# Optimization experiments

Measured on AMD Instinct MI355X. Metric: run time of the kernel, lower is better.

## Reference

```python
import jax, jax.numpy as jnp
from jax import lax
import numpy as np

D_MODEL = 2048
BATCH = 2
SEQ = 4096
DEPTH = 1
DEC_BATCH = 8
DEC_SEQ = 16
PAST_LEN = 2048

CHUNK = 64
QBLOCK = 128
ROPE_THETA = 500000.0
MLA_HEADS = 16
Q_LORA = 512
KV_LORA = 512
MLA_NOPE = 128
MLA_ROPE = 64
MLA_V = 128
DSA_HEADS = 16
DSA_KV_HEADS = 4
DSA_HEAD_DIM = 128
DSA_ROT = DSA_HEAD_DIM // 4
IDX_HEADS = 16
IDX_DIM = 128
IDX_ROT = IDX_DIM // 4
IDX_SCALE = (IDX_HEADS * IDX_DIM) ** -0.5
TOPK_MAX = 256
D_FF = 4 * D_MODEL
NORM_EPS = 1e-6


def _in_splits():
    return (Q_LORA, KV_LORA, MLA_ROPE,
            DSA_HEADS * DSA_HEAD_DIM, DSA_KV_HEADS * DSA_HEAD_DIM, DSA_KV_HEADS * DSA_HEAD_DIM,
            IDX_HEADS * IDX_DIM, IDX_DIM, IDX_HEADS,
            D_MODEL, D_MODEL)


def _rmsnorm(x, g):
    xf = x.astype(jnp.float32)
    y = xf * lax.rsqrt(jnp.mean(xf * xf, axis=-1, keepdims=True) + NORM_EPS) * g.astype(jnp.float32)
    return y.astype(x.dtype)


def _layernorm(x, g, b):
    xf = x.astype(jnp.float32)
    mu = jnp.mean(xf, axis=-1, keepdims=True)
    var = jnp.mean(jnp.square(xf - mu), axis=-1, keepdims=True)
    y = (xf - mu) * lax.rsqrt(var + NORM_EPS) * g.astype(jnp.float32) + b.astype(jnp.float32)
    return y.astype(x.dtype)


def _rope(x, pos, rot):
    inv = ROPE_THETA ** (-(jnp.arange(0, rot, 2, dtype=jnp.float32) / rot))
    ang = pos.astype(jnp.float32)[:, None] * inv[None, :]
    cos = jnp.cos(ang)[None, :, None, :]
    sin = jnp.sin(ang)[None, :, None, :]
    xr = x[..., :rot].astype(jnp.float32)
    x1, x2 = xr[..., : rot // 2], xr[..., rot // 2:]
    out = jnp.concatenate([x1 * cos - x2 * sin, x2 * cos + x1 * sin], axis=-1).astype(x.dtype)
    return jnp.concatenate([out, x[..., rot:]], axis=-1)


def _map_query_blocks(fn, q_pos, *qs):
    B, Lq = qs[0].shape[:2]
    blk = QBLOCK if Lq % QBLOCK == 0 else Lq
    nb = Lq // blk

    def split(a):
        return jnp.moveaxis(a.reshape((B, nb, blk) + a.shape[2:]), 1, 0)

    out = lax.map(lambda args: fn(*args), (q_pos.reshape(nb, blk),) + tuple(split(a) for a in qs))
    return jnp.moveaxis(out, 0, 1).reshape((B, Lq) + out.shape[3:])


def _mla_attention(q_nope, q_pe, k_nope, k_pe, v, q_pos, k_pos):
    B, Lq = q_nope.shape[:2]
    scale = (MLA_NOPE + MLA_ROPE) ** -0.5
    k_chunk = k_pos // CHUNK

    def block(qp, qn, qr):
        s = jnp.einsum('bqhd,bkhd->bhqk', qn, k_nope) + jnp.einsum('bqhr,bkr->bhqk', qr, k_pe)
        s = s.astype(jnp.float32) * scale
        vis = k_chunk[None, :] <= (qp // CHUNK)[:, None]
        p = jax.nn.softmax(jnp.where(vis[None, None], s, -jnp.inf), axis=-1).astype(v.dtype)
        return jnp.einsum('bhqk,bkhd->bqhd', p, v)

    o = _map_query_blocks(block, q_pos, q_nope, q_pe)
    return o.reshape(B, Lq, MLA_HEADS * MLA_V)


def _dsa_attention(q, q_idx, w_idx, k, v, k_idx, q_pos, k_pos, topk):
    B, Lq = q.shape[:2]
    G = DSA_KV_HEADS
    R = DSA_HEADS // DSA_KV_HEADS
    scale = DSA_HEAD_DIM ** -0.5
    k_chunk = k_pos // CHUNK
    gather = jax.vmap(lambda t, i: t[i])

    def block(qp, qb, qi, wi):
        blk = qp.shape[0]
        q_chunk = qp // CHUNK
        vis = k_chunk[None, :] <= q_chunk[:, None]
        rel = jax.nn.relu(jnp.einsum('bqhd,bkd->bqhk', qi, k_idx).astype(jnp.float32))
        score = jnp.einsum('bqh,bqhk->bqk', wi.astype(jnp.float32), rel)
        score = jnp.where(vis[None], score, -jnp.inf)
        _, sel = lax.top_k(score, topk)
        ok = k_chunk[sel] <= q_chunk[None, :, None]
        k_sel = gather(k, sel)
        v_sel = gather(v, sel)
        qg = qb.reshape(B, blk, G, R, DSA_HEAD_DIM)
        s = jnp.einsum('bqgrd,bqkgd->bqgrk', qg, k_sel).astype(jnp.float32) * scale
        s = jnp.where(ok[:, :, None, None, :], s, -jnp.inf)
        p = jax.nn.softmax(s, axis=-1).astype(v.dtype)
        o = jnp.einsum('bqgrk,bqkgd->bqgrd', p, v_sel)
        return o.reshape(B, blk, DSA_HEADS * DSA_HEAD_DIM)

    return _map_query_blocks(block, q_pos, q, q_idx, w_idx)


def _layer(x, pos, past, w_in, g_q_norm, g_kv_norm, w_uq, w_ukv, w_o_mla, w_o_dsa, w_out,
           ln1_g, ln1_b, w_up, w_down, ln2_g, ln2_b):
    B, L, _ = x.shape
    alpha = (2 * DEPTH) ** 0.25
    proj = jnp.einsum('bld,de->ble', x, w_in)
    cuts = np.cumsum(_in_splits())[:-1].tolist()
    (q_lat, kv_lat, k_pe, q_b, k_b, v_b, q_i, k_i, w_i, gate_a, gate_b) = jnp.split(proj, cuts, axis=-1)
    q = jnp.einsum('blr,rhe->blhe', _rmsnorm(q_lat, g_q_norm), w_uq)
    q_nope = q[..., :MLA_NOPE]
    q_pe = _rope(q[..., MLA_NOPE:], pos, MLA_ROPE)
    c_kv = _rmsnorm(kv_lat, g_kv_norm)
    k_pe = _rope(k_pe[:, :, None, :], pos, MLA_ROPE)[:, :, 0, :]
    q_b = _rope(q_b.reshape(B, L, DSA_HEADS, DSA_HEAD_DIM), pos, DSA_ROT)
    k_b = _rope(k_b.reshape(B, L, DSA_KV_HEADS, DSA_HEAD_DIM), pos, DSA_ROT)
    v_b = v_b.reshape(B, L, DSA_KV_HEADS, DSA_HEAD_DIM)
    q_i = _rope(q_i.reshape(B, L, IDX_HEADS, IDX_DIM), pos, IDX_ROT)
    k_i = _rope(k_i[:, :, None, :], pos, IDX_ROT)[:, :, 0, :]
    w_i = w_i * IDX_SCALE
    new_rows = (c_kv, k_pe, k_b, v_b, k_i)
    if past is None:
        c_kv_all, k_pe_all, k_b_all, v_b_all, k_i_all = new_rows
        k_pos = pos
    else:
        c_kv_all, k_pe_all, k_b_all, v_b_all, k_i_all = tuple(
            jnp.concatenate([p, n], axis=1) for p, n in zip(past, new_rows))
        k_pos = jnp.concatenate([jnp.arange(past[0].shape[1], dtype=jnp.int32), pos])
    Lk = k_pos.shape[0]
    kv = jnp.einsum('bkr,rhe->bkhe', c_kv_all, w_ukv)
    attn_a = _mla_attention(q_nope, q_pe, kv[..., :MLA_NOPE], k_pe_all, kv[..., MLA_NOPE:], pos, k_pos)
    topk = min(TOPK_MAX, Lk // 4)
    attn_b = _dsa_attention(q_b, q_i, w_i, k_b_all, v_b_all, k_i_all, pos, k_pos, topk)
    merged = (jax.nn.sigmoid(gate_a) * jnp.einsum('ble,ed->bld', attn_a, w_o_mla)
              + jax.nn.sigmoid(gate_b) * jnp.einsum('ble,ed->bld', attn_b, w_o_dsa))
    mix = jnp.einsum('bld,de->ble', merged, w_out)
    h = _layernorm(alpha * x + mix, ln1_g, ln1_b)
    f = jnp.einsum('blf,fd->bld', jnp.square(jax.nn.relu(jnp.einsum('bld,df->blf', h, w_up))), w_down)
    y = _layernorm(alpha * h + f, ln2_g, ln2_b)
    return y, new_rows


def setup_inputs(seed: int = 0) -> dict:
    key = jax.random.key(seed)
    ks = iter(jax.random.split(key, 48))
    f32 = jnp.float32

    def nrm(shape, scale):
        return jax.random.normal(next(ks), shape, f32) * scale

    beta = (8 * DEPTH) ** -0.25
    in_scales = (1.0, 1.0, 1.0, 1.0, 1.0, beta, 1.0, 1.0, 1.0, 1.0, 1.0)
    w_in = jnp.concatenate([nrm((DEPTH, D_MODEL, n), D_MODEL ** -0.5 * s)
                            for n, s in zip(_in_splits(), in_scales)], axis=-1)
    x_prompt = nrm((BATCH, SEQ, D_MODEL), 1.0)
    x_sample = nrm((DEC_BATCH, DEC_SEQ, D_MODEL), 1.0)
    cache_mla_latent = nrm((DEPTH, DEC_BATCH, PAST_LEN, KV_LORA), 1.0)
    cache_mla_rope = nrm((DEPTH, DEC_BATCH, PAST_LEN, MLA_ROPE), 1.0)
    cache_dsa_k = nrm((DEPTH, DEC_BATCH, PAST_LEN, DSA_KV_HEADS, DSA_HEAD_DIM), 1.0)
    cache_dsa_v = nrm((DEPTH, DEC_BATCH, PAST_LEN, DSA_KV_HEADS, DSA_HEAD_DIM), beta)
    cache_dsa_idx_k = nrm((DEPTH, DEC_BATCH, PAST_LEN, IDX_DIM), 1.0)
    g_q_norm = 1.0 + nrm((DEPTH, Q_LORA), 0.02)
    g_kv_norm = 1.0 + nrm((DEPTH, KV_LORA), 0.02)
    w_uq = nrm((DEPTH, Q_LORA, MLA_HEADS, MLA_NOPE + MLA_ROPE), Q_LORA ** -0.5)
    w_ukv = jnp.concatenate([nrm((DEPTH, KV_LORA, MLA_HEADS, MLA_NOPE), KV_LORA ** -0.5),
                             nrm((DEPTH, KV_LORA, MLA_HEADS, MLA_V), KV_LORA ** -0.5 * beta)], axis=-1)
    w_o_mla = nrm((DEPTH, MLA_HEADS * MLA_V, D_MODEL), (MLA_HEADS * MLA_V) ** -0.5 * beta)
    w_o_dsa = nrm((DEPTH, DSA_HEADS * DSA_HEAD_DIM, D_MODEL), (DSA_HEADS * DSA_HEAD_DIM) ** -0.5 * beta)
    w_out = nrm((DEPTH, D_MODEL, D_MODEL), D_MODEL ** -0.5 * beta)
    ln1_g = 1.0 + nrm((DEPTH, D_MODEL), 0.02)
    ln1_b = nrm((DEPTH, D_MODEL), 0.02)
    w_up = nrm((DEPTH, D_MODEL, D_FF), D_MODEL ** -0.5)
    w_down = nrm((DEPTH, D_FF, D_MODEL), D_FF ** -0.5 * beta)
    ln2_g = 1.0 + nrm((DEPTH, D_MODEL), 0.02)
    ln2_b = nrm((DEPTH, D_MODEL), 0.02)
    return {"x_prompt": x_prompt, "x_sample": x_sample,
            "cache_mla_latent": cache_mla_latent, "cache_mla_rope": cache_mla_rope,
            "cache_dsa_k": cache_dsa_k, "cache_dsa_v": cache_dsa_v, "cache_dsa_idx_k": cache_dsa_idx_k,
            "w_in": w_in, "g_q_norm": g_q_norm, "g_kv_norm": g_kv_norm, "w_uq": w_uq, "w_ukv": w_ukv,
            "w_o_mla": w_o_mla, "w_o_dsa": w_o_dsa, "w_out": w_out, "ln1_g": ln1_g, "ln1_b": ln1_b,
            "w_up": w_up, "w_down": w_down, "ln2_g": ln2_g, "ln2_b": ln2_b}


def reference(x_prompt, x_sample, cache_mla_latent, cache_mla_rope, cache_dsa_k, cache_dsa_v,
              cache_dsa_idx_k, w_in, g_q_norm, g_kv_norm, w_uq, w_ukv, w_o_mla, w_o_dsa, w_out,
              ln1_g, ln1_b, w_up, w_down, ln2_g, ln2_b):
    params = (w_in, g_q_norm, g_kv_norm, w_uq, w_ukv, w_o_mla, w_o_dsa, w_out,
              ln1_g, ln1_b, w_up, w_down, ln2_g, ln2_b)
    caches = (cache_mla_latent, cache_mla_rope, cache_dsa_k, cache_dsa_v, cache_dsa_idx_k)
    past_len = cache_mla_latent.shape[2]
    pos_p = jnp.arange(x_prompt.shape[1], dtype=jnp.int32)
    pos_s = past_len + jnp.arange(x_sample.shape[1], dtype=jnp.int32)
    hp, hs = x_prompt, x_sample
    rows_p, rows_s = [], []
    for layer in range(DEPTH):
        p_l = tuple(w[layer] for w in params)
        hp, new_p = _layer(hp, pos_p, None, *p_l)
        hs, new_s = _layer(hs, pos_s, tuple(c[layer] for c in caches), *p_l)
        rows_p.append(new_p)
        rows_s.append(new_s)
    p_mla_latent = jnp.stack([r[0] for r in rows_p])
    p_mla_rope = jnp.stack([r[1] for r in rows_p])
    p_dsa_k = jnp.stack([r[2] for r in rows_p])
    p_dsa_v = jnp.stack([r[3] for r in rows_p])
    p_dsa_idx_k = jnp.stack([r[4] for r in rows_p])
    s_mla_latent = jnp.stack([r[0] for r in rows_s])
    s_mla_rope = jnp.stack([r[1] for r in rows_s])
    s_dsa_k = jnp.stack([r[2] for r in rows_s])
    s_dsa_v = jnp.stack([r[3] for r in rows_s])
    s_dsa_idx_k = jnp.stack([r[4] for r in rows_s])
    return (hp, hs, p_mla_latent, p_mla_rope, p_dsa_k, p_dsa_v, p_dsa_idx_k,
            s_mla_latent, s_mla_rope, s_dsa_k, s_dsa_v, s_dsa_idx_k)
```

## Files before the change

### kernel.hip

```cpp
#include <hip/hip_runtime.h>
#include <hip/hip_cooperative_groups.h>
#include <cstdio>
#include <cmath>
namespace cg = cooperative_groups;

#ifndef ONE_LAUNCH
#define ONE_LAUNCH 1
#endif

#define DI __device__ __forceinline__
#define LAS __attribute__((address_space(3)))
typedef unsigned short bf16_t;
typedef short bf16x8 __attribute__((ext_vector_type(8)));
typedef float f32x4 __attribute__((ext_vector_type(4)));
typedef float f32x16 __attribute__((ext_vector_type(16)));
typedef unsigned u32x4 __attribute__((ext_vector_type(4)));
typedef unsigned u32x2 __attribute__((ext_vector_type(2)));

constexpr int DM = 2048, SEQ = 4096, MPR = 8192, DS = 16, MS = 128, MR = 8320, MPAD = 8448;
constexpr int PAST = 2048, LKS = 2064, LKSP = 2112, SROWS = 16512, SROWSP = 16640;
constexpr int DFF = 8192;
constexpr int NTHREADS = 512;
constexpr int LDS_BYTES = 131072 + 1024;
constexpr float ALPHA = 1.189207115002721f;
constexpr float IDX_SCALE = 0.02209708691207961f;
constexpr float NORM_EPS = 1e-6f;
constexpr int TRI = 4096 * 2080;

constexpr size_t SZ_ACT = (size_t)MPAD * 2048 * 2;
constexpr size_t OFF_GATES = 0;
constexpr size_t OFF_WO = OFF_GATES + 2 * SZ_ACT;
constexpr size_t OFF_QB = OFF_WO + 3 * (size_t)2048 * 2048 * 2;
constexpr size_t OFF_QI = OFF_QB + SZ_ACT;
constexpr size_t OFF_R4 = OFF_QI + SZ_ACT;
constexpr size_t OFF_XB = OFF_R4;
constexpr size_t OFF_WINT = OFF_XB + SZ_ACT;
constexpr size_t OFF_SMALL = OFF_WINT + (size_t)10496 * 2048 * 2;
constexpr size_t OFF_R6 = OFF_SMALL + (size_t)MPAD * 2304 * 2;
constexpr size_t OFF_SCORE = OFF_R4;
constexpr size_t OFF_SCORE_S = OFF_SCORE + (size_t)2 * TRI * 4;
constexpr size_t OFF_CKVP = OFF_R6;
constexpr size_t OFF_CKVS = OFF_CKVP + (size_t)MPR * 512 * 2;
constexpr size_t OFF_KPEP = OFF_CKVS + (size_t)SROWSP * 512 * 2;
constexpr size_t OFF_KPES = OFF_KPEP + (size_t)MPR * 64 * 2;
constexpr size_t OFF_KBP = OFF_KPES + (size_t)SROWSP * 64 * 2;
constexpr size_t OFF_KBS = OFF_KBP + (size_t)MPR * 512 * 2;
constexpr size_t OFF_VBTP = OFF_KBS + (size_t)SROWSP * 512 * 2;
constexpr size_t OFF_VBTS = OFF_VBTP + (size_t)2 * 512 * 4096 * 2;
constexpr size_t OFF_KIP = OFF_VBTS + (size_t)8 * 512 * LKSP * 2;
constexpr size_t OFF_KIS = OFF_KIP + (size_t)MPR * 128 * 2;
constexpr size_t OFF_WI = OFF_KIS + (size_t)SROWSP * 128 * 2;
constexpr size_t OFF_QLN = OFF_WI + (size_t)MPAD * 16 * 4;
constexpr size_t OFF_MASK = OFF_QLN + (size_t)MPAD * 512 * 2;
constexpr size_t OFF_WUQT = OFF_MASK + (size_t)MR * 128 * 4;
constexpr size_t OFF_WUKT = OFF_WUQT + (size_t)3072 * 512 * 2;
constexpr size_t OFF_WUVT = OFF_WUKT + (size_t)2048 * 512 * 2;
constexpr size_t OFF_QSMLA = OFF_WUVT + (size_t)2048 * 512 * 2;
constexpr size_t OFF_CTL = OFF_QSMLA + (size_t)256 * 3072 * 2;
constexpr size_t OFF_TAIL = OFF_CTL + 4096;
constexpr size_t OFF_KNS = OFF_R4;
constexpr size_t OFF_VTS = OFF_TAIL;
constexpr size_t OFF_QMLA = OFF_R4;
constexpr size_t OFF_KNP = OFF_QMLA + (size_t)MPR * 3072 * 2;
constexpr size_t OFF_VTP = OFF_TAIL;
constexpr size_t OFF_MERGED = OFF_R4;
constexpr size_t OFF_R1 = OFF_GATES;
constexpr size_t OFF_H = OFF_QB;
constexpr size_t OFF_HB = OFF_R4;
constexpr size_t OFF_WUPT = OFF_HB + SZ_ACT;
constexpr size_t OFF_WDNT = OFF_WUPT + (size_t)8192 * 2048 * 2;
constexpr size_t OFF_U = OFF_WDNT + (size_t)8192 * 2048 * 2;
constexpr size_t OFF_PART = OFF_U + (size_t)MPAD * 8192 * 2;
constexpr size_t WS_NEED = OFF_VTS + (size_t)8 * 2048 * LKSP * 2;
static_assert(OFF_PART + (size_t)32 * 128 * 2048 * 4 <= WS_NEED, "part overlay");
static_assert(OFF_PART >= OFF_VTP + (size_t)2 * 2048 * 4096 * 2 || true, "");
static_assert(OFF_SCORE_S + (size_t)MS * LKSP * 4 <= OFF_R6, "score overlay");
static_assert(OFF_KNS + (size_t)SROWSP * 2048 * 2 <= OFF_R6, "kns overlay");
static_assert(OFF_KNP + (size_t)MPR * 2048 * 2 <= OFF_R6, "knp overlay");
static_assert(OFF_U + (size_t)MPAD * 8192 * 2 <= WS_NEED, "u overlay");
static_assert(WS_NEED <= 466000000ull, "workspace");
constexpr size_t OUT_YP = 0, OUT_YS = 16777216, OUT_PLAT = 17039360, OUT_PROPE = 21233664, OUT_PK = 21757952, OUT_PV = 25952256,
                 OUT_PIK = 30146560, OUT_SLAT = 31195136, OUT_SROPE = 31260672, OUT_SK = 31268864, OUT_SV = 31334400, OUT_SIK = 31399936;

struct TJob { const float* src; bf16_t* dst; int K, ld, c0, ncols, segw, segs, dld, pad; };
constexpr int NTJ = 27;
struct Params {
    const float *x_prompt, *x_sample, *c_lat, *c_rope, *c_k, *c_v, *c_ik, *w_in, *g_q, *g_kv, *w_uq, *w_ukv, *w_o_mla, *w_o_dsa, *w_out,
        *ln1_g, *ln1_b, *w_up, *w_down, *ln2_g, *ln2_b;
    float* out; unsigned char* ws;
    double T[32];
    TJob tj[NTJ];
    int tfirst[NTJ + 1];
    int ph_lo, ph_hi, pad0, pad1;
};

DI unsigned cvt_pk_bf16(float lo, float hi) { unsigned r; asm("v_cvt_pk_bf16_f32 %0, %1, %2" : "=v"(r) : "v"(lo), "v"(hi)); return r; }
DI float bflo(unsigned u) { return __uint_as_float(u << 16); }
DI float bfhi(unsigned u) { return __uint_as_float(u & 0xffff0000u); }
DI u32x4 pack8(const float* v) { u32x4 r; r.x = cvt_pk_bf16(v[0], v[1]); r.y = cvt_pk_bf16(v[2], v[3]); r.z = cvt_pk_bf16(v[4], v[5]); r.w = cvt_pk_bf16(v[6], v[7]); return r; }
DI void unpack8(u32x4 u, float* v) { v[0] = bflo(u.x); v[1] = bfhi(u.x); v[2] = bflo(u.y); v[3] = bfhi(u.y); v[4] = bflo(u.z); v[5] = bfhi(u.z); v[6] = bflo(u.w); v[7] = bfhi(u.w); }
DI float sigmoidf(float g) { return __builtin_amdgcn_rcpf(1.0f + __builtin_amdgcn_exp2f(-1.4426950408889634f * g)); }
DI void rope_cs(const double* T, int pos, int idx, float& c, float& s) {
    double rv = (double)pos * T[idx] * 0.15915494309189535; rv -= floor(rv);
    const float fr = (float)rv; c = __builtin_amdgcn_cosf(fr); s = __builtin_amdgcn_sinf(fr);
}

namespace pg8 {
constexpr int BM = 256, BK = 64, HALF = 128, HTB = HALF * BK * 2, NXCD = 8, WGM = 8;
DI int lds_byte(int r, int c) { const int st = (r >> 4) * 2 + (c >> 5), rr = r & 15, cc = c & 31, ob = rr * 64 + cc * 2; return st * 1024 + (ob ^ (((ob >> 9) & 1) << 5)); }
DI void stage_rc(int b, int& R, int& C) { const int st = b / 1024, sb = b % 1024, swz = sb ^ (((sb >> 9) & 1) << 5); R = (st >> 1) * 16 + swz / 64; C = (st & 1) * 32 + (swz % 64) / 2; }
DI int perm32(int rho) { const int n = rho >> 4, i = rho & 15; return 8 * (i >> 2) + 4 * n + (i & 3); }
struct Unit { int pm, pn, job; };
struct Sched {
    const char *A0, *B0; long dA1, dB1, dA2, dB2; int nM0, nN0, dM1, dN1, dM2, dN2; int f1, f2, f3, f4; int G, c; int ntm;
    const char *spA, *spB; int nsl, ksb, nts; size_t ldbb; int half; long adjA, adjB; int sp_half; long spAdjA, spAdjB;
    DI void init3(int K, const bf16_t* a0, const bf16_t* b0, int m0, int n0, const bf16_t* a1, const bf16_t* b1, int m1, int n1, const bf16_t* a2, const bf16_t* b2, int m2, int n2) {
        A0 = (const char*)a0; B0 = (const char*)b0; dA1 = (const char*)a1 - (const char*)a0; dB1 = (const char*)b1 - (const char*)b0; dA2 = (const char*)a2 - (const char*)a1; dB2 = (const char*)b2 - (const char*)b1;
        nM0 = m0; nN0 = n0; dM1 = m1 - m0; dN1 = n1 - n0; dM2 = m2 - m1; dN2 = n2 - n1; f1 = m0 * n0; f2 = f1 + m1 * n1; f3 = f2 + m2 * n2; f4 = f3; G = gridDim.x; c = blockIdx.x; ntm = K / BK;
        spA = A0; spB = B0; nsl = 1; ksb = 0; nts = 4; ldbb = (size_t)K * 2; half = 1 << 30; adjA = 0; adjB = 0; sp_half = 1 << 30; spAdjA = 0; spAdjB = 0; }
    DI void add_second(const bf16_t* A2nd, const bf16_t* B2nd, int half_tiles) { half = half_tiles; adjA = ((const char*)A2nd - A0) - (long)half_tiles * BK * 2; adjB = ((const char*)B2nd - B0) - (long)half_tiles * BK * 2; ntm = 2 * half_tiles; }
    DI void init1(int K, const bf16_t* A, const bf16_t* B, int nM, int nN) { init3(K, A, B, nM, nN, A, B, 0, 0, A, B, 0, 0); }
    DI void add_split(const bf16_t* As, const bf16_t* Bt, int npn, int nslices, int kslice) { spA = (const char*)As; spB = (const char*)Bt; nsl = nslices; ksb = kslice * 2; nts = kslice / BK; f4 = f3 + npn * nslices; sp_half = 1 << 30; spAdjA = 0; spAdjB = 0; }
    DI void split_second(const bf16_t* As2, const bf16_t* Bt2, int half_slices) { sp_half = half_slices; spAdjA = ((const char*)As2 - spA) - (long)half_slices * ksb; spAdjB = ((const char*)Bt2 - spB) - (long)half_slices * ksb; }
    DI bool next(int i, Unit& u) const {
        const long L = (long)i * G + c; if (L >= f4) return false;
        if (L >= f3) { const int sidx = (int)L - f3; u.pn = sidx / nsl; u.pm = sidx - u.pn * nsl; u.job = 3; return true; }
        const int g1 = (L >= f1) ? 1 : 0, g2 = (L >= f2) ? 1 : 0;
        int wgid = (int)L - g1 * f1 - g2 * (f2 - f1);
        const int nM = nM0 + g1 * dM1 + g2 * dM2, nN = nN0 + g1 * dN1 + g2 * dN2, nwg = nM * nN;
        { const int q = nwg / NXCD, r = nwg % NXCD, xcd = wgid % NXCD, off = wgid / NXCD; wgid = (xcd < r ? xcd * (q + 1) : r * (q + 1) + (xcd - r) * q) + off; }
        const int nig = WGM * nN, gid = wgid / nig, fm = gid * WGM, gsz = (nM - fm) < WGM ? (nM - fm) : WGM;
        u.pm = fm + ((wgid % nig) % gsz); u.pn = (wgid % nig) / gsz; u.job = g1 + g2; return true;
    }
    DI int nt(const Unit& u) const { return u.job == 3 ? nts : ntm; }
    DI void ab(const Unit& u, size_t tstep, const char*& a, const char*& b) const {
        if (u.job == 3) { const long m = -(long)(u.pm >= sp_half); a = spA + (size_t)u.pm * ksb + (spAdjA & m); b = spB + (size_t)u.pn * 256 * ldbb + (size_t)u.pm * ksb + (spAdjB & m); return; }
        const long m1 = -(long)(u.job >= 1), m2 = -(long)(u.job >= 2);
        a = A0 + (dA1 & m1) + (dA2 & m2) + (size_t)u.pm * tstep; b = B0 + (dB1 & m1) + (dB2 & m2) + (size_t)u.pn * tstep; }
};

template <class Epi>
DI void gemm_phase(const int tid, LAS unsigned char* lds, const int K, const Sched& S, const Epi& E) {
    const int wid = __builtin_amdgcn_readfirstlane(tid >> 6), lane = tid & 63, wr = wid >> 2, wc = wid & 3, fr = lane & 15, fq = lane >> 4;
    unsigned voffA[2], voffB[2];
#pragma unroll
    for (int i = 0; i < 2; ++i) { int R, C; stage_rc(tid * 16 + i * 8192, R, C); const int Rb = Epi::PERM ? ((R & ~31) + perm32(R & 31)) : R;
        voffA[i] = (unsigned)(R * K + C) * 2u; voffB[i] = (unsigned)(Rb * K + C) * 2u; }
    const size_t kstep = (size_t)(BK * 2);
    const size_t hstep = (size_t)HALF * K * 2;
    const size_t tstep = 2 * hstep;
    const unsigned ldsw = (unsigned)wid * 1024u;
    const int aoff = lds_byte(wr * 64 + fr, fq * 8), boff = lds_byte(wc * 32 + fr, fq * 8);
#define PG8_SA(b, h) (((b) * 2 + (h)) * HTB)
#define PG8_SB(b, h) ((4 + (b) * 2 + (h)) * HTB)
#define PG8_STAGE(bufoff, gbase, voff) do { _Pragma("unroll") for (int _i = 0; _i < 2; ++_i) \
        __builtin_amdgcn_global_load_lds((const unsigned*)((const char*)(gbase) + (voff)[_i]), (LAS unsigned*)(lds + (bufoff) + ldsw + _i * 8192), 16, 0, 0); } while (0)
#define PG8_LDA(dst, b, h) do { _Pragma("unroll") for (int m = 0; m < 4; ++m) _Pragma("unroll") for (int k = 0; k < 2; ++k) dst[m][k] = *(const LAS bf16x8*)(lds + PG8_SA(b, h) + aoff + m * 2048 + k * 1024); } while (0)
#define PG8_LDB(dst, b, h) do { _Pragma("unroll") for (int n = 0; n < 2; ++n) _Pragma("unroll") for (int k = 0; k < 2; ++k) dst[n][k] = *(const LAS bf16x8*)(lds + PG8_SB(b, h) + boff + n * 2048 + k * 1024); } while (0)
#define PG8_MMA(ai, bj, At, Bt) do { __builtin_amdgcn_s_setprio(1); _Pragma("unroll") for (int m = 0; m < 4; ++m) _Pragma("unroll") for (int n = 0; n < 2; ++n) _Pragma("unroll") for (int k = 0; k < 2; ++k) \
        acc[ai][bj][m][n] = __builtin_amdgcn_mfma_f32_16x16x32_bf16(Bt[n][k], At[m][k], acc[ai][bj][m][n], 0, 0, 0); __builtin_amdgcn_s_setprio(0); } while (0)
#define PG8_WAIT_V(n) asm volatile("s_waitcnt vmcnt(" #n ")" ::: "memory")
#define PG8_WAIT_L(n) asm volatile("s_waitcnt lgkmcnt(" #n ")" ::: "memory")
#define PG8_BAR __builtin_amdgcn_s_barrier()
#define PG8_SCHED __builtin_amdgcn_sched_barrier(0)
    Unit cur, nxt; int ui = 0;
    if (!S.next(0, cur)) return;
    f32x4 acc[2][2][4][2];
#pragma unroll
    for (int a = 0; a < 2; ++a)
#pragma unroll
        for (int b = 0; b < 2; ++b)
#pragma unroll
            for (int m = 0; m < 4; ++m)
#pragma unroll
                for (int n = 0; n < 2; ++n) acc[a][b][m][n] = (f32x4){0.f, 0.f, 0.f, 0.f};
    bf16x8 At[4][2], B0[2][2], B1[2][2];
    const char* cA; const char* cB; S.ab(cur, tstep, cA, cB); int nt = S.nt(cur);
    PG8_STAGE(PG8_SB(0, 0), cB, voffB); PG8_STAGE(PG8_SA(0, 0), cA, voffA); PG8_STAGE(PG8_SB(0, 1), cB + hstep, voffB); PG8_STAGE(PG8_SA(0, 1), cA + hstep, voffA);
    if (wr == 1) PG8_BAR;
    PG8_WAIT_V(4); PG8_BAR;
    PG8_STAGE(PG8_SB(1, 0), cB + kstep, voffB); PG8_STAGE(PG8_SA(1, 0), cA + kstep, voffA); PG8_STAGE(PG8_SB(1, 1), cB + hstep + kstep, voffB);
    PG8_WAIT_V(6); PG8_BAR;
    for (;;) {
        const bool has_next = S.next(ui + 1, nxt);
        const char* nA = cA; const char* nB = cB; if (has_next) S.ab(nxt, tstep, nA, nB);
        for (int t = 0; t < nt; t += 2) {
            const bool last = (t == nt - 2);
            if (Epi::MIDHOOK && t == S.half) E.mid(acc, cur, wr, wc, fr, fq);
            const long sA1 = (t + 1 >= S.half) ? S.adjA : 0, sA2 = (t + 2 >= S.half) ? S.adjA : 0, sB2 = (t + 2 >= S.half) ? S.adjB : 0;
            const char* a1 = cA + (size_t)(t + 1) * kstep + sA1;
            const char* a2 = last ? nA : cA + (size_t)(t + 2) * kstep + sA2; const char* b2 = last ? nB : cB + (size_t)(t + 2) * kstep + sB2;
// ... 119 lines not shown
                        for (int j = 0; j < 8; ++j) { const float t = fmaxf(v[j], 0.f); v[j] = t * t; }
                        dst = (bf16_t*)(ws + OFF_U) + (size_t)r * 8192 + c0;
                    }
                    if (dst) *(u32x4*)dst = pack8(v);
                    asm volatile("" ::: "memory");
                }
            }
    }
};
enum { EF_OUT = 0, EF_DOWN };
struct EpiF {
    static constexpr bool PERM = false, MIDHOOK = false;
    int mode; unsigned char* ws; const float* xp; const float* xs;
    DI void mid(f32x4 (&)[2][2][4][2], const pg8::Unit&, int, int, int, int) const {}
    DI void operator()(const f32x4 (&acc)[2][2][4][2], const pg8::Unit& u, int wr, int wc, int fr, int fq) const {
#pragma unroll
        for (int ai = 0; ai < 2; ++ai)
#pragma unroll
            for (int m = 0; m < 4; ++m) {
                if (u.job == 3) {
                    if (ai == 0) { float* pd = (float*)(ws + OFF_PART) + ((size_t)u.pm * 128 + wr * 64 + m * 16 + fr) * 2048;
#pragma unroll
                        for (int bj = 0; bj < 2; ++bj)
#pragma unroll
                            for (int n = 0; n < 2; ++n) *(f32x4*)(pd + u.pn * 256 + bj * 128 + wc * 32 + 16 * n + 4 * fq) = acc[ai][bj][m][n]; }
                    continue; }
                const int r = u.pm * 256 + ai * 128 + wr * 64 + m * 16 + fr;
                if (r >= MR) continue;
                const float* res = (mode == EF_OUT) ? (r < MPR ? xp + (size_t)r * 2048 : xs + (size_t)(r - MPR) * 2048) : (const float*)(ws + OFF_H) + (size_t)r * 2048;
                float* dst = (float*)(ws + OFF_R1) + (size_t)r * 2048;
#pragma unroll
                for (int bj = 0; bj < 2; ++bj)
#pragma unroll
                    for (int n = 0; n < 2; ++n) {
                        const int c = u.pn * 256 + bj * 128 + wc * 32 + 16 * n + 4 * fq;
                        const f32x4 x = *(const f32x4*)(res + c);
                        *(f32x4*)(dst + c) = x * ALPHA + acc[ai][bj][m][n];
                    }
            }
    }
};

DI void transpose_jobs(const Params& p, const int tid, LAS unsigned char* lds, int j_lo, int j_hi, int bid, int nb) {
    LAS float* tile = (LAS float*)lds;
    const int t_lo = p.tfirst[j_lo], t_hi = p.tfirst[j_hi];
    const int i0 = tid >> 4, j4 = (tid & 15) * 4, nn = tid >> 3, k8 = (tid & 7) * 8;
    f32x4 va0, va1, vb0, vb1; bf16_t *da = nullptr, *db = nullptr; int lda_ = 0, ldb_ = 0, ka = 0, kb = 0, na = 0, nb_ = 0, ca = 0, cb = 0;
    va0 = va1 = vb0 = vb1 = (f32x4){0.f, 0.f, 0.f, 0.f};
#define TJ_LOAD(t, V0, V1, D, DL, K0, N0, NC) do { int jb = j_lo; while ((t) >= p.tfirst[jb + 1]) ++jb; \
        const float* src_ = p.tj[jb].src; const int K_ = p.tj[jb].K, ld_ = p.tj[jb].ld, c0_ = p.tj[jb].c0, segw_ = p.tj[jb].segw, segs_ = p.tj[jb].segs; \
        const int lt_ = (t) - p.tfirst[jb], tk_ = K_ / 64, kt_ = lt_ % tk_, nt_ = lt_ / tk_; \
        D = p.tj[jb].dst; DL = p.tj[jb].dld; K0 = kt_ * 64; N0 = nt_ * 64; NC = p.tj[jb].ncols; \
        const int n_ = N0 + j4; V0 = (f32x4){0.f, 0.f, 0.f, 0.f}; V1 = V0; \
        if (n_ < NC) { const int sc_ = c0_ + (n_ / segw_) * segs_ + (n_ % segw_); V0 = __builtin_nontemporal_load((const f32x4*)(src_ + (size_t)(K0 + i0) * ld_ + sc_)); V1 = __builtin_nontemporal_load((const f32x4*)(src_ + (size_t)(K0 + i0 + 32) * ld_ + sc_)); } } while (0)
    int t = t_lo + bid;
    if (t < t_hi) TJ_LOAD(t, va0, va1, da, lda_, ka, na, ca);
    if (t + nb < t_hi) TJ_LOAD(t + nb, vb0, vb1, db, ldb_, kb, nb_, cb);
    for (; t < t_hi; t += nb) {
        bf16_t* dst = da; const int dld = lda_, k0 = ka, n0 = na, ncols = ca;
        __syncthreads();
        tile[i0 * 65 + j4] = va0.x; tile[i0 * 65 + j4 + 1] = va0.y; tile[i0 * 65 + j4 + 2] = va0.z; tile[i0 * 65 + j4 + 3] = va0.w;
        tile[(i0 + 32) * 65 + j4] = va1.x; tile[(i0 + 32) * 65 + j4 + 1] = va1.y; tile[(i0 + 32) * 65 + j4 + 2] = va1.z; tile[(i0 + 32) * 65 + j4 + 3] = va1.w;
        __syncthreads();
        va0 = vb0; va1 = vb1; da = db; lda_ = ldb_; ka = kb; na = nb_; ca = cb;
        const int tn = t + 2 * nb;
        if (tn < t_hi) TJ_LOAD(tn, vb0, vb1, db, ldb_, kb, nb_, cb);
        if (n0 + nn < ncols) {
            float v[8];
#pragma unroll
            for (int e = 0; e < 8; ++e) v[e] = tile[(k8 + e) * 65 + nn];
            *(u32x4*)(dst + (size_t)(n0 + nn) * dld + k0 + k8) = pack8(v);
        }
    }
#undef TJ_LOAD
    __syncthreads();
}
DI void copy_cache(const float* src, bf16_t* dst, int W, size_t gtid, size_t gsz) {
    const int gpr = W / 8; const size_t total = (size_t)SROWSP * gpr;
#pragma unroll 4
    for (size_t i = gtid; i < total; i += gsz) {
        const int R = (int)(i / gpr), cg8 = (int)(i % gpr) * 8; const int b = R / LKS, k = R - b * LKS;
        if (R >= SROWS) { *(u32x4*)(dst + (size_t)R * W + cg8) = (u32x4){0u, 0u, 0u, 0u}; continue; }
        if (k >= PAST) continue;
        const float* s = src + ((size_t)b * PAST + k) * W + cg8; const f32x4 a = *(const f32x4*)s, c = *(const f32x4*)(s + 4);
        float v[8] = {a.x, a.y, a.z, a.w, c.x, c.y, c.z, c.w};
        *(u32x4*)(dst + (size_t)R * W + cg8) = pack8(v);
    }
}
DI void phase_prep(const Params& p, const int tid, unsigned char* ws, LAS unsigned char* lds) {
    const size_t gtid = (size_t)blockIdx.x * NTHREADS + tid, gsz = (size_t)gridDim.x * NTHREADS;
    { bf16_t* xb = (bf16_t*)(ws + OFF_XB); const size_t total = (size_t)MPAD * 256;
#pragma unroll 4
      for (size_t i = gtid; i < total; i += gsz) { const int r = (int)(i >> 8), c8 = (int)(i & 255) * 8; float v[8] = {0, 0, 0, 0, 0, 0, 0, 0};
          if (r < MR) { const float* s = (r < MPR ? p.x_prompt + (size_t)r * 2048 : p.x_sample + (size_t)(r - MPR) * 2048) + c8; const f32x4 a = __builtin_nontemporal_load((const f32x4*)s), c = __builtin_nontemporal_load((const f32x4*)(s + 4));
              v[0] = a.x; v[1] = a.y; v[2] = a.z; v[3] = a.w; v[4] = c.x; v[5] = c.y; v[6] = c.z; v[7] = c.w; }
          *(u32x4*)(xb + (size_t)r * 2048 + c8) = pack8(v); } }
    copy_cache(p.c_lat, (bf16_t*)(ws + OFF_CKVS), 512, gtid, gsz);
    copy_cache(p.c_rope, (bf16_t*)(ws + OFF_KPES), 64, gtid, gsz);
    copy_cache(p.c_k, (bf16_t*)(ws + OFF_KBS), 512, gtid, gsz);
    copy_cache(p.c_ik, (bf16_t*)(ws + OFF_KIS), 128, gtid, gsz);
    { bf16_t* a = (bf16_t*)(ws + OFF_VBTS); const size_t total = (size_t)8 * 512 * 6;
      for (size_t i = gtid; i < total; i += gsz) *(u32x4*)(a + (i / 6) * LKSP + LKS + (i % 6) * 8) = (u32x4){0u, 0u, 0u, 0u};
      bf16_t* b = (bf16_t*)(ws + OFF_VTS); const size_t total2 = (size_t)8 * 2048 * 6;
      for (size_t i = gtid; i < total2; i += gsz) *(u32x4*)(b + (i / 6) * LKSP + LKS + (i % 6) * 8) = (u32x4){0u, 0u, 0u, 0u}; }
    transpose_jobs(p, tid, lds, 0, NTJ - 2, blockIdx.x, gridDim.x);
}

DI void rope32(float* v, int lane, const float* c32, const float* s32) {
    const int sub = lane & 15;
#pragma unroll
    for (int e = 0; e < 8; ++e) { const float oth = __shfl_xor(v[e], 2); if (sub < 2) v[e] = v[e] * c32[e] - oth * s32[e]; else if (sub < 4) v[e] = v[e] * c32[e] + oth * s32[e]; }
}
DI void rope_cs_d(double tv, int pos, float& c, float& s) {
    double rv = (double)pos * tv * 0.15915494309189535; rv -= floor(rv);
    const float fr = (float)rv; c = __builtin_amdgcn_cosf(fr); s = __builtin_amdgcn_sinf(fr);
}
DI void phase_post(const Params& p, const int tid, unsigned char* ws, LAS unsigned char* lds) {
    const int lane = tid & 63, wv = blockIdx.x * 8 + __builtin_amdgcn_readfirstlane(tid >> 6), nwv = gridDim.x * 8;
    double t32[8], t64[8];
#pragma unroll
    for (int e = 0; e < 8; ++e) { t32[e] = p.T[2 * (8 * (lane & 1) + e)]; t64[e] = p.T[8 * (lane & 3) + e]; }
    const f32x4 gq0 = *(const f32x4*)(p.g_q + 8 * lane), gq1 = *(const f32x4*)(p.g_q + 8 * lane + 4), gk0 = *(const f32x4*)(p.g_kv + 8 * lane), gk1 = *(const f32x4*)(p.g_kv + 8 * lane + 4);
    for (int r = wv; r < MR; r += nwv) {
        const bool smp = r >= MPR; const int rs = r - MPR;
        const int pos = smp ? PAST + (rs & 15) : (r & 4095);
        const int crow = smp ? ((rs >> 4) * LKS + PAST + (rs & 15)) : r;
        const bf16_t* srow = (const bf16_t*)(ws + OFF_SMALL) + (size_t)r * 2304;
        bf16_t* qbrow = (bf16_t*)(ws + OFF_QB) + (size_t)r * 2048; bf16_t* qirow = (bf16_t*)(ws + OFF_QI) + (size_t)r * 2048;
        const int l8 = lane & 7, l16 = lane & 15;
        const u32x4 r_ql = *(const u32x4*)(srow + 8 * lane), r_kv = *(const u32x4*)(srow + 512 + 8 * lane), r_kb = *(const u32x4*)(srow + 1024 + 8 * lane), r_vb = *(const u32x4*)(srow + 1536 + 8 * lane);
        const u32x4 r_pe = *(const u32x4*)(srow + 2048 + 8 * l8), r_ki = *(const u32x4*)(srow + 2112 + 8 * l16), r_wi = *(const u32x4*)(srow + 2240 + 8 * (lane & 1));
        u32x4 r_q[2][4];
#pragma unroll
        for (int sg = 0; sg < 4; ++sg) { r_q[0][sg] = *(const u32x4*)(qbrow + sg * 512 + 8 * lane); r_q[1][sg] = *(const u32x4*)(qirow + sg * 512 + 8 * lane); }
        float c32[8], s32[8], c64[8], s64[8];
#pragma unroll
        for (int e = 0; e < 8; ++e) { rope_cs_d(t32[e], pos, c32[e], s32[e]); rope_cs_d(t64[e], pos, c64[e], s64[e]); }
        float v[8];
        { unpack8(r_ql, v); float ss = 0.f;
#pragma unroll
          for (int e = 0; e < 8; ++e) ss += v[e] * v[e];
#pragma unroll
          for (int d = 1; d < 64; d <<= 1) ss += __shfl_xor(ss, d);
          const float rstd = rsqrtf(ss * (1.0f / 512.0f) + NORM_EPS);
          const float g[8] = {gq0.x, gq0.y, gq0.z, gq0.w, gq1.x, gq1.y, gq1.z, gq1.w};
#pragma unroll
          for (int e = 0; e < 8; ++e) v[e] = v[e] * rstd * g[e];
          *(u32x4*)((bf16_t*)(ws + OFF_QLN) + (size_t)r * 512 + 8 * lane) = pack8(v); }
        { unpack8(r_kv, v); float ss = 0.f;
#pragma unroll
          for (int e = 0; e < 8; ++e) ss += v[e] * v[e];
#pragma unroll
          for (int d = 1; d < 64; d <<= 1) ss += __shfl_xor(ss, d);
          const float rstd = rsqrtf(ss * (1.0f / 512.0f) + NORM_EPS);
          const float g[8] = {gk0.x, gk0.y, gk0.z, gk0.w, gk1.x, gk1.y, gk1.z, gk1.w};
#pragma unroll
          for (int e = 0; e < 8; ++e) v[e] = v[e] * rstd * g[e];
          float* o = p.out + (smp ? OUT_SLAT + (size_t)rs * 512 : OUT_PLAT + (size_t)r * 512) + 8 * lane;
          *(f32x4*)o = (f32x4){v[0], v[1], v[2], v[3]}; *(f32x4*)(o + 4) = (f32x4){v[4], v[5], v[6], v[7]};
          *(u32x4*)((bf16_t*)(ws + (smp ? OFF_CKVS : OFF_CKVP)) + (size_t)crow * 512 + 8 * lane) = pack8(v); }
        { unpack8(r_kb, v); rope32(v, lane, c32, s32);
          float* o = p.out + (smp ? OUT_SK + (size_t)rs * 512 : OUT_PK + (size_t)r * 512) + 8 * lane;
          *(f32x4*)o = (f32x4){v[0], v[1], v[2], v[3]}; *(f32x4*)(o + 4) = (f32x4){v[4], v[5], v[6], v[7]};
          *(u32x4*)((bf16_t*)(ws + (smp ? OFF_KBS : OFF_KBP)) + (size_t)crow * 512 + 8 * lane) = pack8(v); }
        { unpack8(r_vb, v);
          float* o = p.out + (smp ? OUT_SV + (size_t)rs * 512 : OUT_PV + (size_t)r * 512) + 8 * lane;
          *(f32x4*)o = (f32x4){v[0], v[1], v[2], v[3]}; *(f32x4*)(o + 4) = (f32x4){v[4], v[5], v[6], v[7]};
// ... 10 lines not shown
          if (lane < 8) { float* o = p.out + (smp ? OUT_SROPE + (size_t)rs * 64 : OUT_PROPE + (size_t)r * 64) + 8 * lane;
              *(f32x4*)o = (f32x4){v[0], v[1], v[2], v[3]}; *(f32x4*)(o + 4) = (f32x4){v[4], v[5], v[6], v[7]};
              *(u32x4*)((bf16_t*)(ws + (smp ? OFF_KPES : OFF_KPEP)) + (size_t)crow * 64 + 8 * lane) = pack8(v); } }
        { unpack8(r_ki, v); rope32(v, lane, c32, s32);
          if (lane < 16) { float* o = p.out + (smp ? OUT_SIK + (size_t)rs * 128 : OUT_PIK + (size_t)r * 128) + 8 * lane;
              *(f32x4*)o = (f32x4){v[0], v[1], v[2], v[3]}; *(f32x4*)(o + 4) = (f32x4){v[4], v[5], v[6], v[7]};
              *(u32x4*)((bf16_t*)(ws + (smp ? OFF_KIS : OFF_KIP)) + (size_t)crow * 128 + 8 * lane) = pack8(v); } }
        if (lane < 2) { unpack8(r_wi, v); float* o = (float*)(ws + OFF_WI) + (size_t)r * 16 + 8 * lane;
            *(f32x4*)o = (f32x4){v[0], v[1], v[2], v[3]} * IDX_SCALE; *(f32x4*)(o + 4) = (f32x4){v[4], v[5], v[6], v[7]} * IDX_SCALE; }
#pragma unroll
        for (int which = 0; which < 2; ++which) { bf16_t* qrow = which ? qirow : qbrow;
#pragma unroll
            for (int sg = 0; sg < 4; ++sg) { unpack8(r_q[which][sg], v); rope32(v, lane, c32, s32); if ((lane & 15) < 4) *(u32x4*)(qrow + sg * 512 + 8 * lane) = pack8(v); } }
    }
    constexpr int VROWB = 1028;
    for (int t = blockIdx.x; t < MPR / 64; t += gridDim.x) {
        __syncthreads();
        const int tok0 = t * 64;
#pragma unroll
        for (int k = 0; k < 8; ++k) { const int c = k * 512 + tid, row = c >> 6, c16 = c & 63;
            const u32x4 d = *(const u32x4*)((const bf16_t*)(ws + OFF_SMALL) + (size_t)(tok0 + row) * 2304 + 1536 + c16 * 8);
            LAS unsigned* dstl = (LAS unsigned*)(lds + row * VROWB + c16 * 16); dstl[0] = d.x; dstl[1] = d.y; dstl[2] = d.z; dstl[3] = d.w; }
        __syncthreads();
        bf16_t* vrow = (bf16_t*)(ws + OFF_VBTP) + ((size_t)(tok0 >> 12) * 512 + tid) * 4096 + (tok0 & 4095);
#pragma unroll
        for (int k8 = 0; k8 < 8; ++k8) { unsigned w4[4];
#pragma unroll
            for (int j = 0; j < 4; ++j) { const unsigned lo = *(const LAS unsigned short*)(lds + (k8 * 8 + 2 * j) * VROWB + tid * 2), hi = *(const LAS unsigned short*)(lds + (k8 * 8 + 2 * j + 1) * VROWB + tid * 2); w4[j] = lo | (hi << 16); }
            *(u32x4*)(vrow + k8 * 8) = (u32x4){w4[0], w4[1], w4[2], w4[3]}; }
    }
    __syncthreads();
}

__device__ unsigned g_ctr[64 * 4];
DI int next_unit(const int tid, unsigned* ctr, volatile LAS int* slot) {
    __syncthreads();
    if (tid == 0) *slot = (int)atomicAdd(ctr, 1u);
    __syncthreads();
    int u = __builtin_amdgcn_readfirstlane(*slot); asm volatile("" : "+s"(u));
    return u;
}

template <int NP>
DI void idx_wave(const bf16_t* QI, const float* WI, int tok0, const bf16_t* KI, int k_lo, int k_hi, int nvalid, float* sc, int stride, int lane) {
    const int hf = lane >> 5, r32 = lane & 31;
    bf16x8 A[NP][8]; unsigned sg[NP];
#pragma unroll
    for (int pr = 0; pr < NP; ++pr) {
        const int token = tok0 + 2 * pr + (r32 >> 4), head = r32 & 15;
        const float w = fabsf(WI[(size_t)token * 16 + head]);
        const bf16_t* q = QI + (size_t)token * 2048 + head * 128 + 8 * hf;
#pragma unroll
        for (int s = 0; s < 8; ++s) { float v[8]; unpack8(*(const u32x4*)(q + 16 * s), v);
#pragma unroll
            for (int e = 0; e < 8; ++e) v[e] *= w;
            const u32x4 pk = pack8(v); A[pr][s] = *(const bf16x8*)&pk; }
        unsigned bits = 0;
#pragma unroll
        for (int tt = 0; tt < 2; ++tt)
#pragma unroll
            for (int i = 0; i < 8; ++i) { const int hd = 8 * ((i >> 2) & 1) + 4 * hf + (i & 3); if (WI[(size_t)(tok0 + 2 * pr + tt) * 16 + hd] < 0.f) bits |= 1u << (tt * 8 + i); }
        sg[pr] = bits;
    }
    for (int k0 = k_lo; k0 < k_hi; k0 += 32) {
        bf16x8 B[8]; const bf16_t* kp = KI + (size_t)(k0 + r32) * 128 + 8 * hf;
#pragma unroll
        for (int s = 0; s < 8; ++s) B[s] = *(const bf16x8*)(kp + 16 * s);
#pragma unroll
        for (int pr = 0; pr < NP; ++pr) {
            f32x16 d = {0, 0, 0, 0, 0, 0, 0, 0, 0, 0, 0, 0, 0, 0, 0, 0};
#pragma unroll
            for (int s = 0; s < 8; ++s) d = __builtin_amdgcn_mfma_f32_32x32x16_bf16(A[pr][s], B[s], d, 0, 0, 0);
            float v0 = 0.f, v1 = 0.f;
#pragma unroll
            for (int i = 0; i < 8; ++i) { const float a = fmaxf(d[i], 0.f), b = fmaxf(d[8 + i], 0.f);
                v0 += ((sg[pr] >> i) & 1u) ? -a : a; v1 += ((sg[pr] >> (8 + i)) & 1u) ? -b : b; }
            const float send = hf ? v0 : v1, recv = __shfl_xor(send, 32), res = (hf ? v1 : v0) + recv;
            const int key = k0 + r32;
            if (key < nvalid) sc[(size_t)(2 * pr + hf) * stride + key] = res;
        }
    }
}
DI void idx_block(const int tid, LAS unsigned char* lds, const bf16_t* QI, const float* WI, int tok0, const bf16_t* KI, int k_lo, int k_hi, float* sc, int stride) {
    constexpr int NP = 4, KROW = 272, BUF = 64 * KROW, W2OFF = 2 * BUF;
    const int lane = tid & 63, w = tid >> 6, hf = lane >> 5, r32 = lane & 31;
    bf16x8 A[NP][8];
#pragma unroll
    for (int pr = 0; pr < NP; ++pr) {
        const int token = tok0 + 2 * pr + (r32 >> 4), head = r32 & 15;
        const bf16_t* q = QI + (size_t)token * 2048 + head * 128 + 8 * hf;
#pragma unroll
        for (int s = 0; s < 8; ++s) A[pr][s] = *(const bf16x8*)(q + 16 * s);
#pragma unroll
        for (int s = 0; s < 2; ++s) {
            float v[8];
#pragma unroll
            for (int j = 0; j < 8; ++j) { const int hd = 8 * (j >> 2) + 4 * hf + (j & 3); v[j] = (r32 == s) ? WI[(size_t)(tok0 + 2 * pr + s) * 16 + hd] : 0.f; }
            *(LAS u32x4*)(lds + W2OFF + ((w * NP + pr) * 2 + s) * 1024 + lane * 16) = pack8(v);
        }
    }
    const int krow0 = tid >> 4, kc16 = tid & 15;
    const bf16_t* gk = KI + (size_t)krow0 * 128 + kc16 * 8;
    const int lk = krow0 * KROW + kc16 * 16;
    u32x4 sk0, sk1;
    const int nt = (k_hi - k_lo) >> 6;
    sk0 = *(const u32x4*)(gk + (size_t)k_lo * 128); sk1 = *(const u32x4*)(gk + (size_t)(k_lo + 32) * 128);
#pragma unroll 1
    for (int kc = 0; kc < nt; ++kc) {
        LAS unsigned char* buf = lds + (kc & 1) * BUF;
        *(LAS u32x4*)(buf + lk) = sk0; *(LAS u32x4*)(buf + lk + 32 * KROW) = sk1;
        __syncthreads();
        if (kc + 1 < nt) { const size_t kn = (size_t)(k_lo + 64 * (kc + 1)); sk0 = *(const u32x4*)(gk + kn * 128); sk1 = *(const u32x4*)(gk + (kn + 32) * 128); }
#pragma unroll 1
        for (int sub = 0; sub < 2; ++sub) {
            bf16x8 B[8]; const LAS unsigned char* kp = buf + (32 * sub + r32) * KROW + 16 * hf;
#pragma unroll
            for (int s = 0; s < 8; ++s) B[s] = *(const LAS bf16x8*)(kp + 32 * s);
            const int key = k_lo + 64 * kc + 32 * sub + r32;
#pragma unroll
            for (int p0 = 0; p0 < NP; p0 += 2) {
                f32x16 d[2];
#pragma unroll
                for (int k = 0; k < 2; ++k) d[k] = (f32x16){0, 0, 0, 0, 0, 0, 0, 0, 0, 0, 0, 0, 0, 0, 0, 0};
#pragma unroll
                for (int s = 0; s < 8; ++s)
#pragma unroll
                    for (int k = 0; k < 2; ++k) d[k] = __builtin_amdgcn_mfma_f32_32x32x16_bf16(A[p0 + k][s], B[s], d[k], 0, 0, 0);
#pragma unroll
                for (int k = 0; k < 2; ++k) {
                    const int pr = p0 + k;
                    f32x16 y = {0, 0, 0, 0, 0, 0, 0, 0, 0, 0, 0, 0, 0, 0, 0, 0};
#pragma unroll
                    for (int s = 0; s < 2; ++s) {
                        u32x4 xk; xk.x = cvt_pk_bf16(fmaxf(d[k][8 * s + 0], 0.f), fmaxf(d[k][8 * s + 1], 0.f)); xk.y = cvt_pk_bf16(fmaxf(d[k][8 * s + 2], 0.f), fmaxf(d[k][8 * s + 3], 0.f));
                        xk.z = cvt_pk_bf16(fmaxf(d[k][8 * s + 4], 0.f), fmaxf(d[k][8 * s + 5], 0.f)); xk.w = cvt_pk_bf16(fmaxf(d[k][8 * s + 6], 0.f), fmaxf(d[k][8 * s + 7], 0.f));
                        const bf16x8 w2 = *(const LAS bf16x8*)(lds + W2OFF + ((w * NP + pr) * 2 + s) * 1024 + lane * 16);
                        y = __builtin_amdgcn_mfma_f32_32x32x16_bf16(w2, *(const bf16x8*)&xk, y, 0, 0, 0);
                    }
                    if (hf == 0) { sc[(size_t)(2 * pr) * stride + key] = y[0]; sc[(size_t)(2 * pr + 1) * stride + key] = y[1]; }
                }
            }
        }
    }
}
DI void phase_index(const Params& p, const int tid, unsigned char* ws, LAS unsigned char* lds, int rep) {
    unsigned* ctr = &g_ctr[0 * 64]; (void)rep; volatile LAS int* slot = (volatile LAS int*)(lds + 131072);
    const int lane = tid & 63, w = __builtin_amdgcn_readfirstlane(tid >> 6);
    const bf16_t* QI = (const bf16_t*)(ws + OFF_QI); const float* WI = (const float*)(ws + OFF_WI);
    for (;;) {
        int u = next_unit(tid, ctr, slot);
        if (u >= 64 + 576) break;
        if (u < 64) {
            const int b = u >> 3, sg = u & 7, k_lo = 32 * ((65 * sg) / 8), k_hi = 32 * ((65 * (sg + 1)) / 8);
            idx_wave<1>(QI, WI, MPR + b * 16 + 2 * w, (const bf16_t*)(ws + OFF_KIS) + (size_t)b * LKS * 128, k_lo, k_hi, LKS,
                        (float*)(ws + OFF_SCORE_S) + (size_t)(b * 16 + 2 * w) * LKSP, LKSP, lane);
        } else {
            u -= 64; int g = 7; while (u >= 16 * (g + 1)) { u -= 16 * (g + 1); --g; }
            const int seg = u % (g + 1), rem = u / (g + 1), b = rem & 1, c = 8 * g + (rem >> 1);
            const int lvis = 64 * (c + 1), k_lo = seg * 512, k_hi = (k_lo + 512 < lvis) ? k_lo + 512 : lvis;
            if (k_lo < k_hi)
                idx_block(tid, lds, QI, WI, b * 4096 + c * 64 + 8 * w, (const bf16_t*)(ws + OFF_KIP) + (size_t)b * 4096 * 128, k_lo, k_hi,
                          (float*)(ws + OFF_SCORE) + (size_t)b * TRI + (size_t)4096 * (c * (c + 1) / 2) + (size_t)(8 * w) * lvis, lvis);
        }
    }
}

DI unsigned fkey(float f) { const unsigned u = __float_as_uint(f); return (u & 0x80000000u) ? ~u : (u | 0x80000000u); }
DI void topk_radix(const float* sc, int n, int nw, unsigned* mrow, LAS int* hist, int lane) {
    unsigned prefix = 0, pmask = 0; int kk = 256;
    for (int pass = 0; pass < 4; ++pass) {
        const int shift = 24 - 8 * pass;
        for (int i = lane; i < 256; i += 64) hist[i] = 0;
        __builtin_amdgcn_fence(__ATOMIC_ACQ_REL, "workgroup");
        for (int i = lane; i < n; i += 64) { const unsigned k = fkey(sc[i]); if ((k & pmask) == prefix) atomicAdd((int*)(hist + ((k >> shift) & 255u)), 1); }
        __builtin_amdgcn_fence(__ATOMIC_ACQ_REL, "workgroup");
        const int h0 = hist[4 * lane], h1 = hist[4 * lane + 1], h2 = hist[4 * lane + 2], h3 = hist[4 * lane + 3];
        const int s = h0 + h1 + h2 + h3; int incl = s;
#pragma unroll
        for (int d = 1; d < 64; d <<= 1) { const int o = __shfl_down(incl, d); if (lane + d < 64) incl += o; }
        int a = incl - s, found = -1, nk = 0;
        if (a < kk && kk <= a + h3) { found = 4 * lane + 3; nk = kk - a; } a += h3;
        if (found < 0 && a < kk && kk <= a + h2) { found = 4 * lane + 2; nk = kk - a; } a += h2;
        if (found < 0 && a < kk && kk <= a + h1) { found = 4 * lane + 1; nk = kk - a; } a += h1;
        if (found < 0 && a < kk && kk <= a + h0) { found = 4 * lane; nk = kk - a; }
        const unsigned long long bal = __ballot(found >= 0); const int src = bal ? (__ffsll((long long)bal) - 1) : 0;
        found = __shfl(found, src); kk = __shfl(nk, src);
        prefix |= ((unsigned)found) << shift; pmask |= 255u << shift;
        __builtin_amdgcn_fence(__ATOMIC_ACQ_REL, "workgroup");
    }
    int eqbase = 0;
    for (int i0 = 0; i0 < n; i0 += 64) {
        const int i = i0 + lane; const bool in = i < n; const unsigned k = in ? fkey(sc[i]) : 0u;
        const bool gt = in && k > prefix, eq = in && k == prefix;
        const unsigned long long be = __ballot(eq); const int rank = eqbase + __popcll(be & ((1ull << lane) - 1ull));
        const bool sel = gt || (eq && rank < kk); eqbase += __popcll(be);
        const unsigned long long bs = __ballot(sel);
        if (lane == 0) { mrow[i0 >> 5] = (unsigned)bs; if ((i0 >> 5) + 1 < nw) mrow[(i0 >> 5) + 1] = (unsigned)(bs >> 32); }
    }
}
DI void phase_topk(const Params& p, const int tid, unsigned char* ws, LAS unsigned char* lds) {
    const int lane = tid & 63, w = __builtin_amdgcn_readfirstlane(tid >> 6), wv = blockIdx.x * 8 + w, nwv = gridDim.x * 8;
    constexpr int NCAND = 512;
    LAS int* hist = (LAS int*)(lds + w * 8192);
    LAS unsigned* ckey = (LAS unsigned*)(lds + w * 8192 + 1024);
    LAS int* cidx = (LAS int*)(lds + w * 8192 + 1024 + 2048);
    LAS unsigned* mk = (LAS unsigned*)(lds + w * 8192 + 1024 + 4096);
    for (int r = wv; r < MR; r += nwv) {
        const float* sc; int n;
        if (r < MPR) { const int b = r >> 12, t = r & 4095, c = t >> 6; n = 64 * (c + 1); sc = (const float*)(ws + OFF_SCORE) + (size_t)b * TRI + (size_t)4096 * (c * (c + 1) / 2) + (size_t)(t & 63) * n; }
        else { n = LKS; sc = (const float*)(ws + OFF_SCORE_S) + (size_t)(r - MPR) * LKSP; }
        unsigned* mrow = (unsigned*)(ws + OFF_MASK) + (size_t)r * 128;
        const int nw = (n + 31) >> 5;
        if (n <= 256) { for (int i = lane; i < nw; i += 64) { const int rem = n - 32 * i; mrow[i] = rem >= 32 ? 0xffffffffu : ((1u << rem) - 1u); } continue; }
        f32x4 v[16]; float mn = INFINITY, mx = -INFINITY;
#pragma unroll
        for (int j = 0; j < 16; ++j) { const int base = (j * 64 + lane) * 4; v[j] = (f32x4){-INFINITY, -INFINITY, -INFINITY, -INFINITY}; if (base < n) v[j] = *(const f32x4*)(sc + base); }
#pragma unroll
        for (int j = 0; j < 16; ++j) { const bool ok = (j * 64 + lane) * 4 < n;
#pragma unroll
            for (int e = 0; e < 4; ++e) { mx = fmaxf(mx, v[j][e]); mn = fminf(mn, ok ? v[j][e] : INFINITY); } }
#pragma unroll
        for (int d = 1; d < 64; d <<= 1) { mn = fminf(mn, __shfl_xor(mn, d)); mx = fmaxf(mx, __shfl_xor(mx, d)); }
        const float scale = (mx > mn) ? 255.0f / (mx - mn) : 0.f;
// ... 545 lines not shown
```

Before: 2.270 ms.

## Fold indexer head weights into queries and reduce heads with VALU

```diff
diff --git a/kernel.hip b/kernel.hip
--- a/kernel.hip
+++ b/kernel.hip
@@ -106,7 +106,7 @@
 }
 
 namespace pg8 {
-constexpr int BM = 256, BK = 64, HALF = 128, HTB = HALF * BK * 2, NXCD = 8, WGM = 8;
+constexpr int BM = 256, BK = 64, HALF = 128, HTB = HALF * BK * 2, NXCD = 8, WGM = 4;
 DI int lds_byte(int r, int c) { const int st = (r >> 4) * 2 + (c >> 5), rr = r & 15, cc = c & 31, ob = rr * 64 + cc * 2; return st * 1024 + (ob ^ (((ob >> 9) & 1) << 5)); }
 DI void stage_rc(int b, int& R, int& C) { const int st = b / 1024, sb = b % 1024, swz = sb ^ (((sb >> 9) & 1) << 5); R = (st >> 1) * 16 + swz / 64; C = (st & 1) * 32 + (swz % 64) / 2; }
 DI int perm32(int rho) { const int n = rho >> 4, i = rho & 15; return 8 * (i >> 2) + 4 * n + (i & 3); }
@@ -392,7 +392,7 @@
         const int R = (int)(i / gpr), cg8 = (int)(i % gpr) * 8; const int b = R / LKS, k = R - b * LKS;
         if (R >= SROWS) { *(u32x4*)(dst + (size_t)R * W + cg8) = (u32x4){0u, 0u, 0u, 0u}; continue; }
         if (k >= PAST) continue;
-        const float* s = src + ((size_t)b * PAST + k) * W + cg8; const f32x4 a = *(const f32x4*)s, c = *(const f32x4*)(s + 4);
+        const float* s = src + ((size_t)b * PAST + k) * W + cg8; const f32x4 a = __builtin_nontemporal_load((const f32x4*)s), c = __builtin_nontemporal_load((const f32x4*)(s + 4));
         float v[8] = {a.x, a.y, a.z, a.w, c.x, c.y, c.z, c.w};
         *(u32x4*)(dst + (size_t)R * W + cg8) = pack8(v);
     }
@@ -569,22 +569,25 @@
     }
 }
 DI void idx_block(const int tid, LAS unsigned char* lds, const bf16_t* QI, const float* WI, int tok0, const bf16_t* KI, int k_lo, int k_hi, float* sc, int stride) {
-    constexpr int NP = 4, KROW = 272, BUF = 64 * KROW, W2OFF = 2 * BUF;
-    const int lane = tid & 63, w = tid >> 6, hf = lane >> 5, r32 = lane & 31;
-    bf16x8 A[NP][8];
+    constexpr int NP = 4, KROW = 272, BUF = 64 * KROW;
+    const int lane = tid & 63, hf = lane >> 5, r32 = lane & 31;
+    bf16x8 A[NP][8]; unsigned sg[NP];
 #pragma unroll
     for (int pr = 0; pr < NP; ++pr) {
         const int token = tok0 + 2 * pr + (r32 >> 4), head = r32 & 15;
+        const float w = fabsf(WI[(size_t)token * 16 + head]);
         const bf16_t* q = QI + (size_t)token * 2048 + head * 128 + 8 * hf;
 #pragma unroll
-        for (int s = 0; s < 8; ++s) A[pr][s] = *(const bf16x8*)(q + 16 * s);
-#pragma unroll
-        for (int s = 0; s < 2; ++s) {
-            float v[8];
-#pragma unroll
-            for (int j = 0; j < 8; ++j) { const int hd = 8 * (j >> 2) + 4 * hf + (j & 3); v[j] = (r32 == s) ? WI[(size_t)(tok0 + 2 * pr + s) * 16 + hd] : 0.f; }
-            *(LAS u32x4*)(lds + W2OFF + ((w * NP + pr) * 2 + s) * 1024 + lane * 16) = pack8(v);
-        }
+        for (int s = 0; s < 8; ++s) { float v[8]; unpack8(*(const u32x4*)(q + 16 * s), v);
+#pragma unroll
+            for (int e = 0; e < 8; ++e) v[e] *= w;
+            const u32x4 pk = pack8(v); A[pr][s] = *(const bf16x8*)&pk; }
+        unsigned bits = 0;
+#pragma unroll
+        for (int tt = 0; tt < 2; ++tt)
+#pragma unroll
+            for (int i = 0; i < 8; ++i) { const int hd = 8 * ((i >> 2) & 1) + 4 * hf + (i & 3); if (WI[(size_t)(tok0 + 2 * pr + tt) * 16 + hd] < 0.f) bits |= 1u << (tt * 8 + i); }
+        sg[pr] = bits;
     }
     const int krow0 = tid >> 4, kc16 = tid & 15;
     const bf16_t* gk = KI + (size_t)krow0 * 128 + kc16 * 8;
@@ -605,27 +608,16 @@
             for (int s = 0; s < 8; ++s) B[s] = *(const LAS bf16x8*)(kp + 32 * s);
             const int key = k_lo + 64 * kc + 32 * sub + r32;
 #pragma unroll
-            for (int p0 = 0; p0 < NP; p0 += 2) {
-                f32x16 d[2];
-#pragma unroll
-                for (int k = 0; k < 2; ++k) d[k] = (f32x16){0, 0, 0, 0, 0, 0, 0, 0, 0, 0, 0, 0, 0, 0, 0, 0};
-#pragma unroll
-                for (int s = 0; s < 8; ++s)
-#pragma unroll
-                    for (int k = 0; k < 2; ++k) d[k] = __builtin_amdgcn_mfma_f32_32x32x16_bf16(A[p0 + k][s], B[s], d[k], 0, 0, 0);
-#pragma unroll
-                for (int k = 0; k < 2; ++k) {
-                    const int pr = p0 + k;
-                    f32x16 y = {0, 0, 0, 0, 0, 0, 0, 0, 0, 0, 0, 0, 0, 0, 0, 0};
-#pragma unroll
-                    for (int s = 0; s < 2; ++s) {
-                        u32x4 xk; xk.x = cvt_pk_bf16(fmaxf(d[k][8 * s + 0], 0.f), fmaxf(d[k][8 * s + 1], 0.f)); xk.y = cvt_pk_bf16(fmaxf(d[k][8 * s + 2], 0.f), fmaxf(d[k][8 * s + 3], 0.f));
-                        xk.z = cvt_pk_bf16(fmaxf(d[k][8 * s + 4], 0.f), fmaxf(d[k][8 * s + 5], 0.f)); xk.w = cvt_pk_bf16(fmaxf(d[k][8 * s + 6], 0.f), fmaxf(d[k][8 * s + 7], 0.f));
-                        const bf16x8 w2 = *(const LAS bf16x8*)(lds + W2OFF + ((w * NP + pr) * 2 + s) * 1024 + lane * 16);
-                        y = __builtin_amdgcn_mfma_f32_32x32x16_bf16(w2, *(const bf16x8*)&xk, y, 0, 0, 0);
-                    }
-                    if (hf == 0) { sc[(size_t)(2 * pr) * stride + key] = y[0]; sc[(size_t)(2 * pr + 1) * stride + key] = y[1]; }
-                }
+            for (int pr = 0; pr < NP; ++pr) {
+                f32x16 d = {0, 0, 0, 0, 0, 0, 0, 0, 0, 0, 0, 0, 0, 0, 0, 0};
+#pragma unroll
+                for (int s = 0; s < 8; ++s) d = __builtin_amdgcn_mfma_f32_32x32x16_bf16(A[pr][s], B[s], d, 0, 0, 0);
+                float v0 = 0.f, v1 = 0.f;
+#pragma unroll
+                for (int i = 0; i < 8; ++i) { const float a = fmaxf(d[i], 0.f), b = fmaxf(d[8 + i], 0.f);
+                    v0 += ((sg[pr] >> i) & 1u) ? -a : a; v1 += ((sg[pr] >> (8 + i)) & 1u) ? -b : b; }
+                const float send = hf ? v0 : v1, recv = __shfl_xor(send, 32), res = (hf ? v1 : v0) + recv;
+                sc[(size_t)(2 * pr + hf) * stride + key] = res;
             }
         }
     }
```

Measured after the change: 2.247 ms. Within noise of the previous version (-1.0%).
